# Performance work log

Measured on AMD Instinct MI355X. Metric: run time of the kernel, lower is better.

Reference implementation:

```python
import jax, jax.numpy as jnp
from jax import lax
import numpy as np

D_MODEL = 1024
BATCH = 16
SEQ = 256
DEPTH = 2
DEC_BATCH = 4
DEC_SEQ = 2048
PAST_LEN = 512

GRID_W = 64
HEAD_DIM = 64
H_A = 8
KVH_A = 2
H_B = 4
H_C = 4
WINDOW = 128
BLOCK = 128
NA_ROWS = 8
NA_COLS = 16
ROPE_BASE = 10000.0
N_EXPERTS = 16
CAPACITY_FACTOR = 2
D_FF = 1024
LN_EPS = 1e-6


F32 = jnp.float32


def _split_sizes():
    qa, kva = H_A * HEAD_DIM, KVH_A * HEAD_DIM
    b, c = H_B * HEAD_DIM, H_C * HEAD_DIM
    return [qa, kva, kva, b, b, b, c, c, c, c]


def _layernorm(x, g, b):
    xf = x.astype(F32)
    mu = xf.mean(-1, keepdims=True)
    var = jnp.square(xf - mu).mean(-1, keepdims=True)
    return ((xf - mu) * lax.rsqrt(var + LN_EPS) * g.astype(F32) + b.astype(F32)).astype(x.dtype)


def _modulation(cond, w, b):
    m = jax.nn.silu(cond) @ w + b
    return [p[:, None, :] for p in jnp.split(m, 6, axis=-1)]


def _project(h, w_in):
    bsz, L = h.shape[:2]
    pts = np.cumsum(_split_sizes())[:-1].tolist()
    qa, ka, va, qb, kb, vb, qc, kc, vc, gc = jnp.split(h @ w_in, pts, axis=-1)
    hd = lambda t, n: t.reshape(bsz, L, n, HEAD_DIM)
    return (hd(qa, H_A), hd(ka, KVH_A), hd(va, KVH_A), hd(qb, H_B), hd(kb, H_B), hd(vb, H_B),
            hd(qc, H_C), hd(kc, H_C), hd(vc, H_C), gc)


def _axial_rope(x):
    L = x.shape[1]
    t = np.arange(L)
    row, col = t // GRID_W, t % GRID_W
    half = HEAD_DIM // 2
    inv = 1.0 / (ROPE_BASE ** (np.arange(0, half, 2) / half))

    def rot(xp, pos):
        ang = jnp.asarray(pos[:, None] * inv[None, :], F32)
        cos, sin = jnp.cos(ang)[None, :, None, :], jnp.sin(ang)[None, :, None, :]
        x1, x2 = jnp.split(xp.astype(F32), 2, axis=-1)
        return jnp.concatenate([x1 * cos - x2 * sin, x1 * sin + x2 * cos], -1)

    xr, xc = jnp.split(x, 2, axis=-1)
    return jnp.concatenate([rot(xr, row), rot(xc, col)], -1).astype(x.dtype)


def _to_blocks(x):
    bsz, L = x.shape[:2]
    return jnp.moveaxis(x.reshape(bsz, L // BLOCK, BLOCK, *x.shape[2:]), 1, 0)


def _from_blocks(x):
    x = jnp.moveaxis(x, 0, 1)
    return x.reshape(x.shape[0], -1, *x.shape[3:])


def _gqa_attn(q, k, v, mask=None, sink=None):
    bsz, Q, H, d = q.shape
    kvh = k.shape[2]
    g = H // kvh
    qg = q.reshape(bsz, Q, kvh, g, d)
    s = jnp.einsum('bqhgd,bkhd->bhgqk', qg, k).astype(F32) * (d ** -0.5)
    if mask is not None:
        s = jnp.where(mask, s, -jnp.inf)
    m = s.max(-1, keepdims=True)
    if sink is not None:
        sk = sink.astype(F32).reshape(kvh, g, 1, 1)
        m = jnp.maximum(m, sk)
    p = jnp.exp(s - m)
    den = p.sum(-1, keepdims=True)
    if sink is not None:
        den = den + jnp.exp(sk - m)
    o = jnp.einsum('bhgqk,bkhd->bqhgd', (p / den).astype(v.dtype), v)
    return o.reshape(bsz, Q, H, d)


def _ctx_attn(q, k, v, sink=None):
    out = lax.map(lambda qb: _gqa_attn(qb, k, v, None, sink), _to_blocks(q))
    return _from_blocks(out)


def _window_attn_latent(q, k, v, kc, vc, sink):
    bsz, L = q.shape[:2]
    nb = L // BLOCK
    Lc = kc.shape[1]

    def windows(t):
        tb = jnp.pad(t, [(0, 0), (BLOCK, BLOCK), (0, 0), (0, 0)]).reshape(bsz, nb + 2, BLOCK, *t.shape[2:])
        return jnp.moveaxis(jnp.concatenate([tb[:, :-2], tb[:, 1:-1], tb[:, 2:]], axis=2), 1, 0)

    qi = np.arange(nb)[:, None, None] * BLOCK + np.arange(BLOCK)[None, :, None]
    kj = np.arange(nb)[:, None, None] * BLOCK - BLOCK + np.arange(3 * BLOCK)[None, None, :]
    band = (np.abs(qi - kj) <= WINDOW) & (kj >= 0) & (kj < L)
    full = jnp.asarray(np.concatenate([band, np.ones((nb, BLOCK, Lc), bool)], -1))

    def blk(args):
        qb, kb, vb, mb = args
        return _gqa_attn(qb, jnp.concatenate([kb, kc], 1), jnp.concatenate([vb, vc], 1), mb, sink)

    out = lax.map(blk, (_to_blocks(q), windows(k), windows(v), full))
    return _from_blocks(out)


def _na_indices(L):
    rows = L // GRID_W
    kh, kw = min(NA_ROWS, rows), min(NA_COLS, GRID_W)
    t = np.arange(L)
    r, c = t // GRID_W, t % GRID_W
    rs = np.clip(r - kh // 2, 0, rows - kh)
    cs = np.clip(c - kw // 2, 0, GRID_W - kw)
    kr = rs[:, None, None] + np.arange(kh)[None, :, None]
    kc = cs[:, None, None] + np.arange(kw)[None, None, :]
    kr, kc = np.broadcast_arrays(kr, kc)
    idx = (kr * GRID_W + kc).reshape(L, kh * kw)
    dr = (kr - r[:, None, None]).reshape(L, -1) + NA_ROWS - 1
    dc = (kc - c[:, None, None]).reshape(L, -1) + NA_COLS - 1
    return idx, dr, dc


def _na_latent(q, k, v, kc, vc, rpb):
    bsz, L, H, d = q.shape
    nb = L // BLOCK
    idx, dr, dc = _na_indices(L)
    K = idx.shape[1]
    bias = jnp.moveaxis(rpb[:, dr, dc].reshape(H, nb, BLOCK, K), 1, 0)
    scale = d ** -0.5

    def blk(args):
        qb, ib, bb = args
        kn, vn = k[:, ib], v[:, ib]
        s_nb = jnp.einsum('bqhd,bqkhd->bhqk', qb, kn).astype(F32) * scale + bb.astype(F32)
        s_cx = jnp.einsum('bqhd,bkhd->bhqk', qb, kc).astype(F32) * scale
        p = jax.nn.softmax(jnp.concatenate([s_nb, s_cx], -1), axis=-1).astype(v.dtype)
        return (jnp.einsum('bhqk,bqkhd->bqhd', p[..., :K], vn)
                + jnp.einsum('bhqk,bkhd->bqhd', p[..., K:], vc))

    out = lax.map(blk, (_to_blocks(q), jnp.asarray(idx.reshape(nb, BLOCK, K), jnp.int32), bias))
    return _from_blocks(out)


def _retention_dir(q, k, v, log_gamma, s0):
    j = np.arange(BLOCK).astype(np.float32)
    rel = j[:, None] - j[None, :]
    lg = log_gamma.astype(F32)
    dmat = jnp.where(jnp.asarray(rel >= 0), jnp.exp(lg[:, None, None] * np.maximum(rel, 0.0)), 0.0)
    xi = jnp.exp(lg[None, :] * (j[:, None] + 1.0))
    zeta = jnp.exp(lg[None, :] * (BLOCK - 1.0 - j)[:, None])
    g_chunk = jnp.exp(lg * BLOCK)

    def step(S, args):
        qc, kc, vc = args
        inner = jnp.einsum('bhij,bjhe->bihe', jnp.einsum('bihd,bjhd->bhij', qc, kc) * dmat, vc)
        cross = jnp.einsum('bihd,bhde->bihe', qc, S) * xi[None, :, :, None]
        S = S * g_chunk[None, :, None, None] + jnp.einsum('bjhd,bjhe->bhde', kc * zeta[None, :, :, None], vc)
        return S, inner + cross

    S, out = lax.scan(step, s0.astype(F32), (_to_blocks(q), _to_blocks(k), _to_blocks(v)))
    return _from_blocks(out), S


def _retention(q, k, v, lg, s0_f, s0_b):
    qf, kf, vf = q.astype(F32), k.astype(F32) * (HEAD_DIM ** -0.5), v.astype(F32)
    of, sf = _retention_dir(qf, kf, vf, lg[0], s0_f)
    ob, sb = _retention_dir(qf[:, ::-1], kf[:, ::-1], vf[:, ::-1], lg[1], s0_b)
    return of + ob[:, ::-1], sf, sb


def _retention_out(o, g, gn_w):
    mu = o.mean(-1, keepdims=True)
    var = jnp.square(o - mu).mean(-1, keepdims=True)
    on = ((o - mu) * lax.rsqrt(var + LN_EPS)).reshape(*g.shape) * gn_w.astype(F32)
    return (jax.nn.silu(g.astype(F32)) * on).astype(g.dtype)


def _mixer_context(h, w_in, w_out, sink, lg, gn_w):
    bsz, L = h.shape[:2]
    qa, ka, va, qb, kb, vb, qc, kc, vc, gc = _project(h, w_in)
    oa = _ctx_attn(qa, ka, va, sink)
    ob = _ctx_attn(qb, kb, vb)
    z = jnp.zeros((bsz, H_C, HEAD_DIM, HEAD_DIM), F32)
    oc, sf, sb = _retention(qc, kc, vc, lg, z, z)
    cat = jnp.concatenate([oa.reshape(bsz, L, -1), ob.reshape(bsz, L, -1), _retention_out(oc, gc, gn_w)], -1)
    return cat @ w_out, (ka, va, kb, vb, jnp.stack([sf, sb], 1))


def _mixer_latent(h, cak, cav, cbk, cbv, cst, w_in, w_out, sink, rpb, lg, gn_w):
    bsz, L = h.shape[:2]
    qa, ka, va, qb, kb, vb, qc, kc, vc, gc = _project(h, w_in)
    oa = _window_attn_latent(_axial_rope(qa), _axial_rope(ka), va, cak, cav, sink)
    ob = _na_latent(qb, kb, vb, cbk, cbv, rpb)
    oc, _, _ = _retention(qc, kc, vc, lg, cst[:, 0], cst[:, 1])
    cat = jnp.concatenate([oa.reshape(bsz, L, -1), ob.reshape(bsz, L, -1), _retention_out(oc, gc, gn_w)], -1)
    return cat @ w_out


def _expert_choice(h, w_router, w_gate_up, w_down):
    n = h.shape[1]
    cap = CAPACITY_FACTOR * n // N_EXPERTS
    aff = jax.nn.softmax((h @ w_router).astype(F32), axis=-1)
    gate, idx = lax.top_k(jnp.swapaxes(aff, 1, 2), cap)

    def per_request(hb, ib, gb):
        xe = hb[ib]
        a, b = jnp.split(jnp.einsum('ecd,edf->ecf', xe, w_gate_up), 2, axis=-1)
        ye = jnp.einsum('ecf,efd->ecd', jax.nn.silu(a) * b, w_down) * gb[..., None].astype(hb.dtype)
        return jnp.zeros_like(hb).at[ib.reshape(-1)].add(ye.reshape(-1, hb.shape[-1]))

    return jax.vmap(per_request)(h, idx, gate)


def setup_inputs(seed: int = 0) -> dict:
    key = jax.random.key(seed)
    ks = jax.random.split(key, 26)
    beta = (8 * DEPTH) ** -0.25
    d_in = sum(_split_sizes())
    nrm = lambda k, shape, s=1.0: jax.random.normal(k, shape, F32) * s
    dec0 = jnp.asarray(np.log(-np.log(1.0 - 2.0 ** (-5.0 - np.arange(H_C)))), F32)
    return {
        "x_prompt": nrm(ks[0], (BATCH, SEQ, D_MODEL)),
        "x_sample": nrm(ks[1], (DEC_BATCH, DEC_SEQ, D_MODEL)),
        "cache_attn_a_k": nrm(ks[2], (DEC_BATCH, DEPTH, PAST_LEN, KVH_A, HEAD_DIM)),
        "cache_attn_a_v": nrm(ks[3], (DEC_BATCH, DEPTH, PAST_LEN, KVH_A, HEAD_DIM)),
        "cache_attn_b_k": nrm(ks[4], (DEC_BATCH, DEPTH, PAST_LEN, H_B, HEAD_DIM)),
        "cache_attn_b_v": nrm(ks[5], (DEC_BATCH, DEPTH, PAST_LEN, H_B, HEAD_DIM)),
        "state_ret": nrm(ks[6], (DEC_BATCH, DEPTH, 2, H_C, HEAD_DIM, HEAD_DIM)),
        "c": nrm(ks[7], (DEC_BATCH, D_MODEL)),
        "c_ctx": nrm(ks[8], (D_MODEL,)),
        "w_ada": nrm(ks[9], (DEPTH, D_MODEL, 6 * D_MODEL), 0.5 * D_MODEL ** -0.5),
        "b_ada": nrm(ks[10], (DEPTH, 6 * D_MODEL), 0.01),
        "w_in": nrm(ks[11], (DEPTH, D_MODEL, d_in), D_MODEL ** -0.5),
        "w_out": nrm(ks[12], (DEPTH, D_MODEL, D_MODEL), beta * D_MODEL ** -0.5),
        "attn_sink": nrm(ks[13], (DEPTH, H_A), 0.5),
        "na_rpb": nrm(ks[14], (DEPTH, H_B, 2 * NA_ROWS - 1, 2 * NA_COLS - 1), 0.5),
        "ret_decay": jnp.broadcast_to(dec0, (DEPTH, 2, H_C)) + nrm(ks[15], (DEPTH, 2, H_C), 0.05),
        "ret_gn": 1.0 + nrm(ks[16], (DEPTH, H_C * HEAD_DIM), 0.02),
        "ln1_g": 1.0 + nrm(ks[17], (DEPTH, D_MODEL), 0.02),
        "ln1_b": nrm(ks[18], (DEPTH, D_MODEL), 0.01),
        "ln2_g": 1.0 + nrm(ks[19], (DEPTH, D_MODEL), 0.02),
        "ln2_b": nrm(ks[20], (DEPTH, D_MODEL), 0.01),
# ... rest of the reference not shown
```

## Files before the change

kernel.hip:

```cpp
#include <hip/hip_runtime.h>
#include <hip/hip_cooperative_groups.h>
#include <cstdio>
namespace cg = cooperative_groups;

#define DI __device__ __forceinline__
typedef short bf16x8 __attribute__((ext_vector_type(8)));
typedef float f32x16 __attribute__((ext_vector_type(16)));
typedef __bf16 bf2_t __attribute__((ext_vector_type(2)));
typedef float f2_t __attribute__((ext_vector_type(2)));
typedef unsigned short u16;
typedef unsigned u32x4 __attribute__((ext_vector_type(4)));
typedef float f32x4 __attribute__((ext_vector_type(4)));
typedef float f32x2 __attribute__((ext_vector_type(2)));

#define MFMA(a, b, c) __builtin_amdgcn_mfma_f32_32x32x16_bf16((a), (b), (c), 0, 0, 0)

#define PROBE 0
constexpr int NTOK = 12288;
constexpr int NCTX = 4096;
constexpr int DM = 1024;
constexpr int DIN = 2560;
constexpr int LDT = 72;
constexpr int LDT2 = 136;
constexpr int NROWS_E = 1536;
// ... 59 lines not shown
    }                                                                                 \
  } while (0)
struct GBar { unsigned* bar; unsigned x, nloc, nx; };
DI void gbar_complete(unsigned* bar, unsigned x, unsigned& nloc, unsigned& nx) {
  const unsigned G = gridDim.x;
  unsigned sum, cnt, mine, sp = 0u;
  for (;;) {
    sum = 0u; cnt = 0u; mine = 0u;
#pragma unroll
    for (unsigned j = 0; j < 16; ++j) {
      const unsigned c = xb_ld(&bar[XB_XCNT(j)]);
      sum += c; cnt += (c > 0u) ? 1u : 0u; mine = (j == x) ? c : mine;
    }
    if (sum == G) break;
    __builtin_amdgcn_s_sleep(1);
    if ((++sp & 255u) == 0u) {
      if (xb_ld(&bar[XB_TMO])) break;
      if (sp > XB_SPIN_CAP) { atomicAdd(&bar[XB_TMO], 1u); break; }
    }
  }
  nloc = mine > 0u ? mine : 1u;
  nx = cnt > 0u ? cnt : 1u;
}
DI void gbar(GBar& b) {
  asm volatile("s_waitcnt vmcnt(0)" ::: "memory");
  __syncthreads();
  if (threadIdx.x == 0) {
    unsigned* bar = b.bar;
    __builtin_amdgcn_s_waitcnt(0);
    if (b.nloc == 0u) gbar_complete(bar, b.x, b.nloc, b.nx);
    const unsigned nloc = b.nloc, nx = b.nx;
    const unsigned old = xb_add(&bar[XB_XSUB(b.x)], 1u);
    const unsigned gen = old / nloc;
    if (old + 1u == (gen + 1u) * nloc) {
      __builtin_amdgcn_fence(__ATOMIC_RELEASE, "agent");
      asm volatile("s_waitcnt vmcnt(0)" ::: "memory");
      const unsigned og = xb_add(&bar[XB_TOP], 1u);
      const unsigned tg = og / nx;
      if (og + 1u == (tg + 1u) * nx) xb_add(&bar[XB_TOPGEN], 1u);
      else XB_SPIN(xb_ld(&bar[XB_TOPGEN]) == tg, bar);
      __builtin_amdgcn_fence(__ATOMIC_ACQUIRE, "agent");
      xb_add(&bar[XB_XGEN(b.x)], 1u);
      asm volatile("s_waitcnt vmcnt(0)" ::: "memory");
    } else {
      XB_SPIN(xb_ld(&bar[XB_XGEN(b.x)]) == gen, bar);
      __builtin_amdgcn_fence(__ATOMIC_ACQUIRE, "agent");
      asm volatile("s_waitcnt vmcnt(0)" ::: "memory");
    }
  }
  __syncthreads();
}

template <class Setup, class Epi>
DI void gemm_phase(char* smem, int s0, int s_end, int s_step, Setup setup, int ldb, Epi epi) {
  if (s0 >= s_end) return;
  u16* sA0 = (u16*)smem;
  u16* sB0 = sA0 + 128 * LDT;
  u16* sA1 = sB0 + 128 * LDT;
  u16* sB1 = sA1 + 128 * LDT;
  const int tid = otid(), lane = tid & 63, w = tid >> 6, r = lane & 31, h = lane >> 5;
  const int a_r0 = tid >> 3, a_c = (tid & 7) * 8;
  const int b_n4 = tid & 31, b_kq = tid >> 5;
  const u16 *apb0, *apb1, *apb2, *apb3;
  const float* bp;
  setup(s0, a_r0, a_c, b_n4, b_kq, apb0, apb1, apb2, apb3, bp);

  u32x4 pa0, pa1, pa2, pa3;
  f32x4 pb[8];

#define G_LOAD(KT)                                                                       \
  {                                                                                      \
    const int k0_ = (KT) * 64;                                                           \
    pa0 = *(const u32x4*)(apb0 + k0_);                                                   \
    pa1 = *(const u32x4*)(apb1 + k0_);                                                   \
    pa2 = *(const u32x4*)(apb2 + k0_);                                                   \
    pa3 = *(const u32x4*)(apb3 + k0_);                                                   \
    _Pragma("unroll") for (int i_ = 0; i_ < 8; ++i_) pb[i_] = *(const f32x4*)(bp + (size_t)(k0_ + i_) * ldb); \
  }
#define G_STAGE(SA, SBB)                                                                 \
  {                                                                                      \
    *(u32x4*)&SA[(a_r0)*LDT + a_c] = pa0;                                                \
    *(u32x4*)&SA[(a_r0 + 32) * LDT + a_c] = pa1;                                         \
    *(u32x4*)&SA[(a_r0 + 64) * LDT + a_c] = pa2;                                         \
    *(u32x4*)&SA[(a_r0 + 96) * LDT + a_c] = pa3;                                         \
    _Pragma("unroll") for (int j_ = 0; j_ < 4; ++j_) {                                   \
      u32x4 pk_;                                                                         \
      pk_.x = pack2(pb[0][j_], pb[1][j_]);                                               \
      pk_.y = pack2(pb[2][j_], pb[3][j_]);                                               \
      pk_.z = pack2(pb[4][j_], pb[5][j_]);                                               \
      pk_.w = pack2(pb[6][j_], pb[7][j_]);                                               \
      *(u32x4*)&SBB[(j_ * 32 + b_n4) * LDT + b_kq * 8] = pk_;                            \
    }                                                                                    \
  }
  const int aoff = (w * 32 + r) * LDT + 8 * h, boff = r * LDT + 8 * h;
#define G_FRAG(BUF, SA, SBB, KS)                                                         \
  {                                                                                      \
    fa[BUF] = *(const bf16x8*)(SA + aoff + (KS) * 16);                                   \
    fb[BUF][0] = *(const bf16x8*)(SBB + boff + (KS) * 16);                               \
    fb[BUF][1] = *(const bf16x8*)(SBB + boff + 32 * LDT + (KS) * 16);                    \
    fb[BUF][2] = *(const bf16x8*)(SBB + boff + 64 * LDT + (KS) * 16);                    \
    fb[BUF][3] = *(const bf16x8*)(SBB + boff + 96 * LDT + (KS) * 16);                    \
  }
#define G_MFMA(BUF)                                                                      \
  {                                                                                      \
    acc[0] = MFMA(fa[BUF], fb[BUF][0], acc[0]);                                          \
    acc[1] = MFMA(fa[BUF], fb[BUF][1], acc[1]);                                          \
    acc[2] = MFMA(fa[BUF], fb[BUF][2], acc[2]);                                          \
// ... 8 lines not shown
    SB();                                                                                \
    G_MFMA(0);                                                                           \
    SB();                                                                                \
    G_FRAG(0, SA, SBB, 2);                                                               \
    SB();                                                                                \
    G_MFMA(1);                                                                           \
    SB();                                                                                \
    G_FRAG(1, SA, SBB, 3);                                                               \
    SB();                                                                                \
    G_MFMA(0);                                                                           \
    SB();                                                                                \
    G_MFMA(1);                                                                           \
    SB();                                                                                \
  }

  G_LOAD(0);
  __syncthreads();
#pragma unroll 1
  for (int s = s0; s < s_end; s += s_step) {
    f32x16 acc[4];
#pragma unroll
    for (int a = 0; a < 4; ++a)
#pragma unroll
      for (int i = 0; i < 16; ++i) acc[a][i] = 0.f;
    const int sn = s + s_step;
    const bool has_next = sn < s_end;
    const u16 *n0 = apb0, *n1 = apb1, *n2 = apb2, *n3 = apb3;
    const float* nbp = bp;
    if (has_next) setup(sn, a_r0, a_c, b_n4, b_kq, n0, n1, n2, n3, nbp);
#pragma unroll 1
    for (int kt = 0; kt < 16; kt += 2) {
      G_STAGE(sA0, sB0);
      __syncthreads();
      G_LOAD(kt + 1);
      G_COMPUTE(sA0, sB0);
      G_STAGE(sA1, sB1);
      __syncthreads();
      {
        int kn = kt + 2;
        if (kt == 14) { apb0 = n0; apb1 = n1; apb2 = n2; apb3 = n3; bp = nbp; kn = 0; }
        G_LOAD(kn);
      }
      G_COMPUTE(sA1, sB1);
    }
    epi(s, acc, w, r, h);
  }
  __syncthreads();
#undef G_LOAD
#undef G_STAGE
#undef G_COMPUTE
#undef G_FRAG
#undef G_MFMA
}

DI void load4x4(const void* base, int stride, bool isf32, int rq, int c4, float v[4][4]) {
  if (isf32) {
#pragma unroll
    for (int i = 0; i < 4; ++i) {
      const float4 x = *(const float4*)((const float*)base + (size_t)(4 * rq + i) * stride + 4 * c4);
      v[i][0] = x.x; v[i][1] = x.y; v[i][2] = x.z; v[i][3] = x.w;
    }
  } else {
#pragma unroll
    for (int i = 0; i < 4; ++i) {
      const uint2 x = *(const uint2*)((const u16*)base + (size_t)(4 * rq + i) * stride + 4 * c4);
      v[i][0] = bflo(x.x); v[i][1] = bfhi(x.x); v[i][2] = bflo(x.y); v[i][3] = bfhi(x.y);
    }
  }
}
DI void store_n(u16* dst, int ld, int row0, int rq, int c4, const float v[4][4]) {
#pragma unroll
  for (int i = 0; i < 4; ++i) {
    uint2 pk = {pack2(v[i][0], v[i][1]), pack2(v[i][2], v[i][3])};
    *(uint2*)&dst[(row0 + 4 * rq + i) * ld + 4 * c4] = pk;
  }
}
DI void store_t(u16* dst, int ld, int col0, int rq, int c4, const float v[4][4], const float s[4]) {
#pragma unroll
  for (int j = 0; j < 4; ++j) {
    uint2 pk = {pack2(v[0][j] * s[0], v[1][j] * s[1]), pack2(v[2][j] * s[2], v[3][j] * s[3])};
    *(uint2*)&dst[(4 * c4 + j) * ld + col0 + 4 * rq] = pk;
  }
}

template <class TileSrc, class BiasF, class TMode>
DI void attn_core(char* smem, const u16* qbase, int ntiles, TileSrc src, BiasF biasf, TMode tmode, float m_init, bool has_sink, u16* obase) {
  u16* sK = (u16*)smem;
  u16* sVT = sK + 64 * LDT;
  const int tid = otid(), lane = tid & 63, w = tid >> 6, r = lane & 31, h = lane >> 5;
  const int rq = tid >> 4, c4 = tid & 15;
  const int ql = w * 32 + r;
  bf16x8 qf[4];
#pragma unroll
  for (int ks = 0; ks < 4; ++ks) qf[ks] = *(const bf16x8*)(qbase + (size_t)ql * DIN + ks * 16 + 8 * h);
  f32x16 O[2];
#pragma unroll
  for (int d = 0; d < 2; ++d)
#pragma unroll
    for (int i = 0; i < 16; ++i) O[d][i] = 0.f;
  float m = m_init, lsum = (has_sink && h == 0) ? 1.f : 0.f;
  const float one4[4] = {1.f, 1.f, 1.f, 1.f};

  u32x4 kraw[4], vraw[4];
#pragma unroll
  for (int i = 0; i < 4; ++i) { kraw[i] = (u32x4){0u, 0u, 0u, 0u}; vraw[i] = (u32x4){0u, 0u, 0u, 0u}; }
  bool cur_f32 = false, nxt_f32 = false;
// ... 153 lines not shown
      const double inv = 1.0 / pow(10000.0, (double)j / 16.0);
      const float ang = (float)((double)pos * inv);
      p.ROPE[idx] = cosf(ang);
      p.ROPE[1024 + idx] = sinf(ang);
    }
  }
  float* scond = (float*)smem;
  for (int item = blockIdx.x; item < 768; item += gridDim.x) {
    const int l = item / 384, ks = (item / 24) % 16, jb = item % 24;
    __syncthreads();
    for (int idx = tid; idx < 320; idx += 256) {
      const int c = idx / 64, k = ks * 64 + (idx & 63);
      const float v = (c == 0) ? p.c_ctx[k] : p.c[(c - 1) * DM + k];
      scond[idx] = silu(v);
    }
    __syncthreads();
    const int j = jb * 256 + tid;
    const float* wp = p.w_ada + ((size_t)l * DM + ks * 64) * 6144 + j;
    float a[5] = {0.f, 0.f, 0.f, 0.f, 0.f};
#pragma unroll 8
    for (int k = 0; k < 64; ++k) {
      const float wv = wp[(size_t)k * 6144];
#pragma unroll
      for (int c = 0; c < 5; ++c) a[c] += scond[c * 64 + k] * wv;
    }
    const float bias = (ks == 0) ? p.b_ada[l * 6144 + j] : 0.f;
#pragma unroll
    for (int c = 0; c < 5; ++c) unsafeAtomicAdd(&p.MOD[(l * 5 + c) * 6144 + j], a[c] + bias);
  }
}

DI int cond_of(int T) { return T < NCTX ? 0 : 1 + ((T - NCTX) >> 11); }

DI void phase0b(const Params& p) {
  const int tid = otid(), lane = tid & 63, w = tid >> 6;
  for (int T = blockIdx.x * 4 + w; T < NTOK; T += gridDim.x * 4) {
    const float* mod = p.MOD + (size_t)cond_of(T) * 6144;
    const float* xr = (T < NCTX) ? (p.x_prompt + (size_t)T * DM) : (p.x_sample + (size_t)(T - NCTX) * DM);
#pragma unroll
    for (int i = 0; i < 4; ++i) {
      const int k = 256 * i + 4 * lane;
      const float4 x = *(const float4*)(xr + k);
      const float4 sc = *(const float4*)(mod + 1024 + k), sh = *(const float4*)(mod + k);
      uint2 pk = {pack2(x.x * (1.f + sc.x) + sh.x, x.y * (1.f + sc.y) + sh.y), pack2(x.z * (1.f + sc.z) + sh.z, x.w * (1.f + sc.w) + sh.w)};
      *(uint2*)(p.H2 + (size_t)T * DM + k) = pk;
    }
  }
}

DI void phase1(const Params& p, char* smem, int l) {
  const float* W = p.w_in + (size_t)l * DM * DIN;
  const int xcd = blockIdx.x & 7, nloc = gridDim.x >> 3;
  auto setup = [&](int s, int ar0, int ac, int n4, int kq, const u16*& q0, const u16*& q1, const u16*& q2, const u16*& q3, const float*& bp) {
    const int tm = 12 * xcd + s % 12, tn = s / 12;
    const u16* ab = p.H2 + ((size_t)tm * 128 + ar0) * DM + ac;
    q0 = ab; q1 = ab + 32 * DM; q2 = ab + 64 * DM; q3 = ab + 96 * DM;
    bp = W + tn * 128 + 4 * n4 + (size_t)(kq * 8) * DIN;
  };
  auto epi = [&](int s, f32x16(&acc)[4], int w, int r, int h) {
    int hq = h;
    asm volatile("" : "+v"(hq));
    const int tm = 12 * xcd + s % 12, tn = s / 12;
    const int m0 = tm * 128, n0 = tn * 128;
    const bool lat = m0 >= NCTX;
    const bool rope = lat && (n0 < 640);
    const int n = n0 + 4 * r;
    const int q = (r >> 2) & 3;
#pragma unroll
    for (int i = 0; i < 16; ++i) {
      const int T = m0 + w * 32 + crow(i, hq);
      float v0 = acc[0][i], v1 = acc[1][i], v2 = acc[2][i], v3 = acc[3][i];
      if (rope) {
        const int t = (T - NCTX) & 2047;
        const int pos = (q < 2) ? (t >> 6) : (t & 63);
        const int jf = 4 * (r & 3);
        const float4 cs = *(const float4*)(p.ROPE + pos * 16 + jf), sn = *(const float4*)(p.ROPE + 1024 + pos * 16 + jf);
        const float o0 = __shfl_xor(v0, 4), o1 = __shfl_xor(v1, 4), o2 = __shfl_xor(v2, 4), o3 = __shfl_xor(v3, 4);
        if (q & 1) { v0 = o0 * sn.x + v0 * cs.x; v1 = o1 * sn.y + v1 * cs.y; v2 = o2 * sn.z + v2 * cs.z; v3 = o3 * sn.w + v3 * cs.w; }
        else { v0 = v0 * cs.x - o0 * sn.x; v1 = v1 * cs.y - o1 * sn.y; v2 = v2 * cs.z - o2 * sn.z; v3 = v3 * cs.w - o3 * sn.w; }
      }
      uint2 pk = {pack2(v0, v1), pack2(v2, v3)};
      *(uint2*)(p.QKV + (size_t)T * DIN + n) = pk;
      if (!lat) {
        const int b = T >> 8, t = T & 255;
        const float4 vv = {v0, v1, v2, v3};
        if (n0 == 512) *(float4*)(p.out + OFF_AK + ((size_t)(b * 2 + l) * 256 + t) * 128 + (n - 512)) = vv;
        else if (n0 == 640) *(float4*)(p.out + OFF_AV + ((size_t)(b * 2 + l) * 256 + t) * 128 + (n - 640)) = vv;
        else if (n0 == 1024 || n0 == 1152) *(float4*)(p.out + OFF_BK + ((size_t)(b * 2 + l) * 256 + t) * 256 + (n - 1024)) = vv;
        else if (n0 == 1280 || n0 == 1408) *(float4*)(p.out + OFF_BV + ((size_t)(b * 2 + l) * 256 + t) * 256 + (n - 1280)) = vv;
      }
      if ((i & 3) == 3) __builtin_amdgcn_sched_barrier(0);
    }
  };
  gemm_phase(smem, blockIdx.x >> 3, 240, nloc, setup, DIN, epi);
}

DI float ret_lg(const Params& p, int l, int dir, int head) { return -__expf(p.decay[(l * 2 + dir) * 4 + head]); }

DI size_t kvs_slot(int req, int head, int dir, int c) { return ((size_t)((req * 4 + head) * 2 + dir) * 16 + c) * 4096; }

DI void retkv_item(const Params& p, char* smem, int l, int req, int head, int c) {
  u16* sKTf = (u16*)smem;
  u16* sKTb = sKTf + 64 * LDT2;
  u16* sVT = sKTb + 64 * LDT2;
  const int tid = otid(), lane = tid & 63, w = tid >> 6, r = lane & 31, h = lane >> 5;
  const int rq = tid >> 4, c4 = tid & 15;
  const int T0 = (req < 16 ? req * 256 : NCTX + (req - 16) * 2048) + c * 128;
  const float lgf = ret_lg(p, l, 0, head), lgb = ret_lg(p, l, 1, head);
  const float one4[4] = {1.f, 1.f, 1.f, 1.f};
  __syncthreads();
#pragma unroll
  for (int half = 0; half < 2; ++half) {
    float v[4][4];
    float sf[4], sb[4];
#pragma unroll
    for (int i = 0; i < 4; ++i) {
      const int j = half * 64 + 4 * rq + i;
      sf[i] = 0.125f * __expf(lgf * (float)(127 - j));
      sb[i] = 0.125f * __expf(lgb * (float)j);
    }
    load4x4(p.QKV + (size_t)(T0 + half * 64) * DIN + 1792 + head * 64, DIN, false, rq, c4, v);
    store_t(sKTf, LDT2, half * 64, rq, c4, v, sf);
    store_t(sKTb, LDT2, half * 64, rq, c4, v, sb);
    load4x4(p.QKV + (size_t)(T0 + half * 64) * DIN + 2048 + head * 64, DIN, false, rq, c4, v);
    store_t(sVT, LDT2, half * 64, rq, c4, v, one4);
  }
  __syncthreads();
  const int dir = w >> 1, mt = w & 1;
  const u16* sKT = dir ? sKTb : sKTf;
  f32x16 acc[2];
#pragma unroll
  for (int nt = 0; nt < 2; ++nt)
#pragma unroll
    for (int i = 0; i < 16; ++i) acc[nt][i] = 0.f;
#pragma unroll
  for (int ks = 0; ks < 8; ++ks) {
    const bf16x8 fa = *(const bf16x8*)&sKT[(mt * 32 + r) * LDT2 + ks * 16 + 8 * h];
#pragma unroll
    for (int nt = 0; nt < 2; ++nt) {
      const bf16x8 fb = *(const bf16x8*)&sVT[(nt * 32 + r) * LDT2 + ks * 16 + 8 * h];
      acc[nt] = MFMA(fa, fb, acc[nt]);
    }
  }
  float* dst = p.KVS + kvs_slot(req, head, dir, c);
#pragma unroll
  for (int nt = 0; nt < 2; ++nt)
#pragma unroll
// ... 239 lines not shown
    sum += __shfl_xor(sum, 32);
    const float mu = sum * (1.f / 64.f);
    float vs = 0.f;
#pragma unroll
    for (int d = 0; d < 2; ++d)
#pragma unroll
      for (int i = 0; i < 16; ++i) { const float t = O[d][i] - mu; vs += t * t; }
    vs += __shfl_xor(vs, 32);
    const float rstd = rsqrtf(vs * (1.f / 64.f) + 1e-6f);
    const u16* grow = p.QKV + (size_t)(T0 + qi) * DIN + 2304 + head * 64;
    const float* gnw = p.gn + l * 256 + head * 64;
    u16* orow = p.CAT + (size_t)(T0 + qi) * DM + 768 + head * 64;
#pragma unroll
    for (int d = 0; d < 2; ++d)
#pragma unroll
      for (int g = 0; g < 4; ++g) {
        const int e = d * 32 + 8 * g + 4 * h;
        const uint2 gr = *(const uint2*)(grow + e);
        const float4 gw = *(const float4*)(gnw + e);
        const float o0 = silu(bflo(gr.x)) * (O[d][4 * g + 0] - mu) * rstd * gw.x;
        const float o1 = silu(bfhi(gr.x)) * (O[d][4 * g + 1] - mu) * rstd * gw.y;
        const float o2 = silu(bflo(gr.y)) * (O[d][4 * g + 2] - mu) * rstd * gw.z;
        const float o3 = silu(bfhi(gr.y)) * (O[d][4 * g + 3] - mu) * rstd * gw.w;
        uint2 pk = {pack2(o0, o1), pack2(o2, o3)};
        *(uint2*)(orow + e) = pk;
      }
  }
}

DI void phase3(const Params& p, char* smem, int l, const float* xc, const float* xl) {
  const float* W = p.w_out + (size_t)l * DM * DM;
  const int xcd = blockIdx.x & 7, nloc = gridDim.x >> 3;
  auto setup = [&](int s, int ar0, int ac, int n4, int kq, const u16*& q0, const u16*& q1, const u16*& q2, const u16*& q3, const float*& bp) {
    const int tm = 12 * xcd + s % 12, tn = s / 12;
    const u16* ab = p.CAT + ((size_t)tm * 128 + ar0) * DM + ac;
    q0 = ab; q1 = ab + 32 * DM; q2 = ab + 64 * DM; q3 = ab + 96 * DM;
    bp = W + tn * 128 + 4 * n4 + (size_t)(kq * 8) * DM;
  };
  auto epi = [&](int s, f32x16(&acc)[4], int w, int r, int h) {
    int hq = h;
    asm volatile("" : "+v"(hq));
    const int tm = 12 * xcd + s % 12, tn = s / 12;
    const int m0 = tm * 128, n0 = tn * 128;
    const float* g1 = p.MOD + (size_t)(l * 5 + cond_of(m0)) * 6144 + 2048;
    const int n = n0 + 4 * r;
    const float4 g = *(const float4*)(g1 + n);
#pragma unroll
    for (int i = 0; i < 16; ++i) {
      const int ml = w * 32 + crow(i, hq);
      const float4 o = {g.x * acc[0][i], g.y * acc[1][i], g.z * acc[2][i], g.w * acc[3][i]};
      *(float4*)(p.PRE + (size_t)(m0 + ml) * DM + n) = o;
    }
  };
  gemm_phase(smem, blockIdx.x >> 3, 96, nloc, setup, DM, epi);
}

DI void phase4(const Params& p, char* smem, int l, const float* xc, const float* xl) {
  float* swr = (float*)smem;
  const int tid = otid(), lane = tid & 63, w = tid >> 6;
  __syncthreads();
  for (int idx = tid; idx < 4096; idx += 256) {
    const float4 x = *(const float4*)(p.w_router + (size_t)l * DM * 16 + idx * 4);
    const int k = idx >> 2, e = (idx & 3) * 4;
    swr[(e + 0) * DM + k] = x.x; swr[(e + 1) * DM + k] = x.y; swr[(e + 2) * DM + k] = x.z; swr[(e + 3) * DM + k] = x.w;
  }
  __syncthreads();
  const float* lg = p.ln1g + l * DM;
  const float* lb = p.ln1b + l * DM;
  for (int T = blockIdx.x * 4 + w; T < NTOK; T += gridDim.x * 4) {
    const float* mod = p.MOD + (size_t)(l * 5 + cond_of(T)) * 6144;
    const float* xrow = (T < NCTX) ? (xc + (size_t)T * DM) : (xl + (size_t)(T - NCTX) * DM);
    float4 x[4];
    float s = 0.f;
#pragma unroll
    for (int i = 0; i < 4; ++i) {
      const float4 pr = *(const float4*)(p.PRE + (size_t)T * DM + 256 * i + 4 * lane);
      const float4 xi = *(const float4*)(xrow + 256 * i + 4 * lane);
      x[i].x = ALPHA * xi.x + pr.x; x[i].y = ALPHA * xi.y + pr.y; x[i].z = ALPHA * xi.z + pr.z; x[i].w = ALPHA * xi.w + pr.w;
      s += x[i].x + x[i].y + x[i].z + x[i].w;
    }
    const float mu = wave_sum(s) * (1.f / 1024.f);
    float vs = 0.f;
#pragma unroll
    for (int i = 0; i < 4; ++i) {
      x[i].x -= mu; x[i].y -= mu; x[i].z -= mu; x[i].w -= mu;
      vs += x[i].x * x[i].x + x[i].y * x[i].y + x[i].z * x[i].z + x[i].w * x[i].w;
    }
    const float rstd = rsqrtf(wave_sum(vs) * (1.f / 1024.f) + 1e-6f);
#pragma unroll
    for (int i = 0; i < 4; ++i) {
      const int k = 256 * i + 4 * lane;
      const float4 g = *(const float4*)(lg + k), bb = *(const float4*)(lb + k);
      float4 y;
      y.x = x[i].x * rstd * g.x + bb.x; y.y = x[i].y * rstd * g.y + bb.y; y.z = x[i].z * rstd * g.z + bb.z; y.w = x[i].w * rstd * g.w + bb.w;
      *(float4*)(p.X + (size_t)T * DM + k) = y;
      const float4 sc = *(const float4*)(mod + 4096 + k), sh = *(const float4*)(mod + 3072 + k);
      float4 hh;
      hh.x = y.x * (1.f + sc.x) + sh.x; hh.y = y.y * (1.f + sc.y) + sh.y; hh.z = y.z * (1.f + sc.z) + sh.z; hh.w = y.w * (1.f + sc.w) + sh.w;
      uint2 pk = {pack2(hh.x, hh.y), pack2(hh.z, hh.w)};
      *(uint2*)(p.H2 + (size_t)T * DM + k) = pk;
      x[i] = hh;
    }
    float a16[16];
#pragma unroll
    for (int e = 0; e < 16; ++e) {
      float a = 0.f;
#pragma unroll
// ... 98 lines not shown
      __syncthreads();
      hist[tid] = 0u;
      __syncthreads();
#pragma unroll
      for (int q = 0; q < 8; ++q)
        if (q < per && (key[q] & mask) == prefix) atomicAdd(&hist[(key[q] >> shift) & 255u], 1u);
      __syncthreads();
      const unsigned hv = hist[tid];
      unsigned total;
      const unsigned incl = block_incl_scan(hv, wsum, lane, w, total);
      const unsigned above = total - incl;
      if (above < remaining && remaining <= above + hv) { bc[0] = (unsigned)tid; bc[1] = remaining - above; }
      __syncthreads();
      const unsigned bsel = bc[0];
      remaining = bc[1];
      prefix |= bsel << shift;
      mask |= 0xFFu << shift;
    }
    const unsigned thr = prefix;
    unsigned ceq = 0u;
#pragma unroll
    for (int q = 0; q < 8; ++q) ceq += (q < per && key[q] == thr) ? 1u : 0u;
    unsigned tot;
    unsigned eq_before = block_incl_scan(ceq, wsum, lane, w, tot) - ceq;
    unsigned selmask = 0u, nsel = 0u;
#pragma unroll
    for (int q = 0; q < 8; ++q) {
      if (q < per) {
        const bool eq = key[q] == thr;
        const bool sel = (key[q] > thr) || (eq && eq_before < remaining);
        eq_before += eq ? 1u : 0u;
        selmask |= sel ? (1u << q) : 0u;
        nsel += sel ? 1u : 0u;
      }
    }
    unsigned row = block_incl_scan(nsel, wsum, lane, w, tot) - nsel;
#pragma unroll
    for (int q = 0; q < 8; ++q) {
      if (q < per && ((selmask >> q) & 1u)) {
        const int tok = base + tid * per + q;
        const int rr = e * NROWS_E + rowbase + (int)row;
        p.SELTOK[rr] = tok;
        p.SELGATE[rr] = __uint_as_float(key[q]);
        p.INV[(size_t)tok * 16 + e] = rr;
        ++row;
      }
    }
  }
}

DI void phase6(const Params& p, char* smem, int l) {
  const int xcd = blockIdx.x & 7, nloc = gridDim.x >> 3;
  auto setup = [&](int s, int ar0, int ac, int n4, int kq, const u16*& q0, const u16*& q1, const u16*& q2, const u16*& q3, const float*& bp) {
    const int e = 2 * xcd + s / 192, rem = s % 192, tn = rem / 12, tm = rem % 12;
    const int* tok = p.SELTOK + e * NROWS_E + tm * 128 + ar0;
    q0 = p.H2 + (size_t)tok[0] * DM + ac; q1 = p.H2 + (size_t)tok[32] * DM + ac;
    q2 = p.H2 + (size_t)tok[64] * DM + ac; q3 = p.H2 + (size_t)tok[96] * DM + ac;
    bp = p.w_gu + ((size_t)l * 16 + e) * DM * 2048 + ((n4 >> 4) & 1) * 1024 + tn * 64 + 4 * (n4 & 15) + (size_t)(kq * 8) * 2048;
  };
  auto epi = [&](int s, f32x16(&acc)[4], int w, int r, int h) {
    int hq = h;
    asm volatile("" : "+v"(hq));
    const int e = 2 * xcd + s / 192, rem = s % 192, tn = rem / 12, tm = rem % 12;
    const int m0 = tm * 128, f0 = tn * 64;
    u16* act = p.ACT + ((size_t)e * NROWS_E + m0) * DM;
#pragma unroll
    for (int i = 0; i < 16; ++i) {
      const int ml = w * 32 + crow(i, hq);
      const float a0 = acc[0][i], a1 = acc[1][i], a2 = acc[2][i], a3 = acc[3][i];
      const float u0 = __shfl_xor(a0, 16), u1 = __shfl_xor(a1, 16), u2 = __shfl_xor(a2, 16), u3 = __shfl_xor(a3, 16);
      if (r < 16) {
        uint2 pk = {pack2(silu(a0) * u0, silu(a1) * u1), pack2(silu(a2) * u2, silu(a3) * u3)};
        *(uint2*)(act + (size_t)ml * DM + f0 + 4 * r) = pk;
      }
      if ((i & 3) == 3) __builtin_amdgcn_sched_barrier(0);
    }
  };
  gemm_phase(smem, blockIdx.x >> 3, 384, nloc, setup, 2048, epi);
}

DI void phase7(const Params& p, char* smem, int l, u16* FF) {
  const int xcd = blockIdx.x & 7, nloc = gridDim.x >> 3;
  auto setup = [&](int s, int ar0, int ac, int n4, int kq, const u16*& q0, const u16*& q1, const u16*& q2, const u16*& q3, const float*& bp) {
    const int e = 2 * xcd + s / 96, rem = s % 96, tn = rem / 12, tm = rem % 12;
    const u16* ab = p.ACT + ((size_t)e * NROWS_E + tm * 128 + ar0) * DM + ac;
    q0 = ab; q1 = ab + 32 * DM; q2 = ab + 64 * DM; q3 = ab + 96 * DM;
    bp = p.w_down + ((size_t)l * 16 + e) * DM * DM + tn * 128 + 4 * n4 + (size_t)(kq * 8) * DM;
  };
  auto epi = [&](int s, f32x16(&acc)[4], int w, int r, int h) {
    int hq = h;
    asm volatile("" : "+v"(hq));
    const int e = 2 * xcd + s / 96, rem = s % 96, tn = rem / 12, tm = rem % 12;
    const int m0 = tm * 128, n0 = tn * 128;
    const float* gate = p.SELGATE + e * NROWS_E + m0;
#pragma unroll
    for (int i = 0; i < 16; ++i) {
      const int ml = w * 32 + crow(i, hq);
      const float g = gate[ml];
      uint2 pk = {pack2(g * acc[0][i], g * acc[1][i]), pack2(g * acc[2][i], g * acc[3][i])};
      *(uint2*)(FF + ((size_t)e * NROWS_E + m0 + ml) * DM + n0 + 4 * r) = pk;
      if ((i & 3) == 3) __builtin_amdgcn_sched_barrier(0);
    }
  };
  gemm_phase(smem, blockIdx.x >> 3, 192, nloc, setup, DM, epi);
}

DI void phase8(const Params& p, int l, float* dst, bool write_h) {
  const int tid = otid(), lane = tid & 63, w = tid >> 6;
  const float* lg = p.ln2g + l * DM;
  const float* lb = p.ln2b + l * DM;
  for (int T = blockIdx.x * 4 + w; T < NTOK; T += gridDim.x * 4) {
    const float* g2 = p.MOD + (size_t)(l * 5 + cond_of(T)) * 6144 + 5120;
    const float* modn = p.MOD + (size_t)(5 + cond_of(T)) * 6144;
    float4 x[4], ff[4];
#pragma unroll
    for (int i = 0; i < 4; ++i) ff[i] = make_float4(0.f, 0.f, 0.f, 0.f);
    const int myinv = p.INV[(size_t)T * 16 + (lane & 15)];
#pragma unroll 1
    for (int e = 0; e < 16; ++e) {
      const int row = __shfl(myinv, e);
      if (row >= 0) {
#pragma unroll
        for (int i = 0; i < 4; ++i) {
          const uint2 y = *(const uint2*)(p.YE + (size_t)row * DM + 256 * i + 4 * lane);
          ff[i].x += bflo(y.x); ff[i].y += bfhi(y.x); ff[i].z += bflo(y.y); ff[i].w += bfhi(y.y);
        }
      }
    }
    float s = 0.f;
#pragma unroll
    for (int i = 0; i < 4; ++i) {
      const int k = 256 * i + 4 * lane;
      const float4 a = *(const float4*)(p.X + (size_t)T * DM + k);
      const float4 f = ff[i];
      const float4 g = *(const float4*)(g2 + k);
      x[i].x = ALPHA * a.x + g.x * f.x; x[i].y = ALPHA * a.y + g.y * f.y; x[i].z = ALPHA * a.z + g.z * f.z; x[i].w = ALPHA * a.w + g.w * f.w;
      s += x[i].x + x[i].y + x[i].z + x[i].w;
    }
    const float mu = wave_sum(s) * (1.f / 1024.f);
    float vs = 0.f;
#pragma unroll
    for (int i = 0; i < 4; ++i) {
      x[i].x -= mu; x[i].y -= mu; x[i].z -= mu; x[i].w -= mu;
      vs += x[i].x * x[i].x + x[i].y * x[i].y + x[i].z * x[i].z + x[i].w * x[i].w;
    }
    const float rstd = rsqrtf(wave_sum(vs) * (1.f / 1024.f) + 1e-6f);
#pragma unroll
    for (int i = 0; i < 4; ++i) {
      const int k = 256 * i + 4 * lane;
      const float4 g = *(const float4*)(lg + k), bb = *(const float4*)(lb + k);
      float4 y;
      y.x = x[i].x * rstd * g.x + bb.x; y.y = x[i].y * rstd * g.y + bb.y; y.z = x[i].z * rstd * g.z + bb.z; y.w = x[i].w * rstd * g.w + bb.w;
      *(float4*)(dst + (size_t)T * DM + k) = y;
      if (write_h) {
        const float4 sc = *(const float4*)(modn + 1024 + k), sh = *(const float4*)(modn + k);
        uint2 pk = {pack2(y.x * (1.f + sc.x) + sh.x, y.y * (1.f + sc.y) + sh.y), pack2(y.z * (1.f + sc.z) + sh.z, y.w * (1.f + sc.w) + sh.w)};
        *(uint2*)(p.H2 + (size_t)T * DM + k) = pk;
// ... 89 lines not shown
```

Measured before the change: 1.568 ms.

## Use 256x128 GEMM tiles with K-step 32 for QKV and expert GEMMs

Adds a new GEMM routine with a 256-row by 128-column output tile, each wave computing 2x4 MFMA blocks over K-steps of 32 instead of 64. The QKV projection and both expert SwiGLU GEMMs move to it, while the output projection keeps the old 128x128 routine. The larger M tile raises reuse of the fp32 weight tile, which is converted to bf16 on staging, and halves the number of output tiles. The SwiGLU epilogue is also rewritten so every lane stores one packed pair. In exchange, each wave holds more accumulators and there are fewer tiles to spread across the blocks, which can hurt load balance.

```diff
diff --git a/kernel.hip b/kernel.hip
--- a/kernel.hip
+++ b/kernel.hip
@@ -135,7 +135,7 @@
 }
 
 template <class Setup, class Epi>
-DI void gemm_phase(char* smem, int s0, int s_end, int s_step, Setup setup, int ldb, Epi epi) {
+DI void gemm_phase128(char* smem, int s0, int s_end, int s_step, Setup setup, int ldb, Epi epi) {
   if (s0 >= s_end) return;
   u16* sA0 = (u16*)smem;
   u16* sB0 = sA0 + 128 * LDT;
@@ -250,6 +250,118 @@
 #undef G_FRAG
 #undef G_MFMA
 }
+#undef SB
+
+template <bool CONTIG, class Setup, class Epi>
+DI void gemm_phase(char* smem, int s0, int s_end, int s_step, Setup setup, int ldb, Epi epi) {
+  asm volatile("" : "+s"(s_end));
+  if (s0 >= s_end) return;
+  constexpr int LDK = 40;
+  u16* sA0 = (u16*)smem;
+  u16* sB0 = sA0 + 256 * LDK;
+  u16* sA1 = sB0 + 128 * LDK;
+  u16* sB1 = sA1 + 256 * LDK;
+  const int tid = otid(), lane = tid & 63, w = tid >> 6, r = lane & 31, h = lane >> 5;
+  const int a_r0 = tid >> 2, a_c = (tid & 3) * 8;
+  const int b_n4 = tid & 31, b_kq = tid >> 5;
+  const u16 *apb0, *apb1, *apb2, *apb3;
+  const float* bp;
+  setup(s0, a_r0, a_c, b_n4, b_kq, apb0, apb1, apb2, apb3, bp);
+
+  u32x4 pa0, pa1, pa2, pa3;
+  f32x4 pb[4];
+
+#define G_LOAD(KT)                                                                       \
+  {                                                                                      \
+    const int k0_ = (KT) * 32;                                                           \
+    pa0 = *(const u32x4*)(apb0 + k0_);                                                   \
+    pa1 = *(const u32x4*)((CONTIG ? apb0 + 64 * DM : apb1) + k0_);                       \
+    pa2 = *(const u32x4*)((CONTIG ? apb0 + 128 * DM : apb2) + k0_);                      \
+    pa3 = *(const u32x4*)((CONTIG ? apb0 + 192 * DM : apb3) + k0_);                      \
+    _Pragma("unroll") for (int i_ = 0; i_ < 4; ++i_) pb[i_] = *(const f32x4*)(bp + (size_t)(k0_ + i_) * ldb); \
+  }
+#define G_STAGE(SA, SBB)                                                                 \
+  {                                                                                      \
+    *(u32x4*)&SA[(a_r0)*LDK + a_c] = pa0;                                                \
+    *(u32x4*)&SA[(a_r0 + 64) * LDK + a_c] = pa1;                                         \
+    *(u32x4*)&SA[(a_r0 + 128) * LDK + a_c] = pa2;                                        \
+    *(u32x4*)&SA[(a_r0 + 192) * LDK + a_c] = pa3;                                        \
+    _Pragma("unroll") for (int j_ = 0; j_ < 4; ++j_) {                                   \
+      uint2 pk_;                                                                         \
+      pk_.x = pack2(pb[0][j_], pb[1][j_]);                                               \
+      pk_.y = pack2(pb[2][j_], pb[3][j_]);                                               \
+      *(uint2*)&SBB[(j_ * 32 + b_n4) * LDK + b_kq * 4] = pk_;                            \
+    }                                                                                    \
+  }
+  const int aoff = (w * 64 + r) * LDK + 8 * h, boff = r * LDK + 8 * h;
+#define G_FRAG(FA, FB, SA, SBB, KS)                                                      \
+  {                                                                                      \
+    FA[0] = *(const bf16x8*)(SA + aoff + (KS) * 16);                                     \
+    FA[1] = *(const bf16x8*)(SA + aoff + 32 * LDK + (KS) * 16);                          \
+    FB[0] = *(const bf16x8*)(SBB + boff + (KS) * 16);                                    \
+    FB[1] = *(const bf16x8*)(SBB + boff + 32 * LDK + (KS) * 16);                         \
+    FB[2] = *(const bf16x8*)(SBB + boff + 64 * LDK + (KS) * 16);                         \
+    FB[3] = *(const bf16x8*)(SBB + boff + 96 * LDK + (KS) * 16);                         \
+  }
+#define G_MFMA(FA, FB)                                                                   \
+  {                                                                                      \
+    _Pragma("unroll") for (int mt_ = 0; mt_ < 2; ++mt_)                                  \
+    _Pragma("unroll") for (int nt_ = 0; nt_ < 4; ++nt_) acc[mt_][nt_] = MFMA(FA[mt_], FB[nt_], acc[mt_][nt_]); \
+  }
+#define SB() __builtin_amdgcn_sched_barrier(0)
+#define G_COMPUTE(SA, SBB)                                                               \
+  {                                                                                      \
+    bf16x8 fa0[2], fb0[4];                                                               \
+    G_FRAG(fa0, fb0, SA, SBB, 0);                                                        \
+    SB();                                                                                \
+    G_MFMA(fa0, fb0);                                                                    \
+    SB();                                                                                \
+    G_FRAG(fa0, fb0, SA, SBB, 1);                                                        \
+    SB();                                                                                \
+    G_MFMA(fa0, fb0);                                                                    \
+    SB();                                                                                \
+  }
+
+  G_LOAD(0);
+  __syncthreads();
+#pragma unroll 1
+  for (int s = s0; s < s_end; s += s_step) {
+    f32x16 acc[2][4];
+#pragma unroll
+    for (int a = 0; a < 2; ++a)
+#pragma unroll
+      for (int b = 0; b < 4; ++b)
+#pragma unroll
+        for (int i = 0; i < 16; ++i) acc[a][b][i] = 0.f;
+    const int sn = s + s_step;
+    const bool has_next = sn < s_end;
+    const u16 *n0 = apb0, *n1 = apb1, *n2 = apb2, *n3 = apb3;
+    const float* nbp = bp;
+    if (has_next) setup(sn, a_r0, a_c, b_n4, b_kq, n0, n1, n2, n3, nbp);
+#pragma unroll 1
+    for (int kt = 0; kt < 32; kt += 2) {
+      G_STAGE(sA0, sB0);
+      __syncthreads();
+      G_LOAD(kt + 1);
+      G_COMPUTE(sA0, sB0);
+      G_STAGE(sA1, sB1);
+      __syncthreads();
+      {
+        int kn = kt + 2;
+        if (kt == 30) { apb0 = n0; apb1 = n1; apb2 = n2; apb3 = n3; bp = nbp; kn = 0; }
+        G_LOAD(kn);
+      }
+      G_COMPUTE(sA1, sB1);
+    }
+    epi(s, acc, w, r, h);
+  }
+  __syncthreads();
+#undef G_LOAD
+#undef G_STAGE
+#undef G_COMPUTE
+#undef G_FRAG
+#undef G_MFMA
+}
 
 DI void load4x4(const void* base, int stride, bool isf32, int rq, int c4, float v[4][4]) {
   if (isf32) {
@@ -509,24 +621,26 @@
   const float* W = p.w_in + (size_t)l * DM * DIN;
   const int xcd = blockIdx.x & 7, nloc = gridDim.x >> 3;
   auto setup = [&](int s, int ar0, int ac, int n4, int kq, const u16*& q0, const u16*& q1, const u16*& q2, const u16*& q3, const float*& bp) {
-    const int tm = 12 * xcd + s % 12, tn = s / 12;
-    const u16* ab = p.H2 + ((size_t)tm * 128 + ar0) * DM + ac;
-    q0 = ab; q1 = ab + 32 * DM; q2 = ab + 64 * DM; q3 = ab + 96 * DM;
-    bp = W + tn * 128 + 4 * n4 + (size_t)(kq * 8) * DIN;
+    const int tm = 6 * xcd + s % 6, tn = s / 6;
+    const u16* ab = p.H2 + ((size_t)tm * 256 + ar0) * DM + ac;
+    q0 = ab; q1 = ab + 64 * DM; q2 = ab + 128 * DM; q3 = ab + 192 * DM;
+    bp = W + tn * 128 + 4 * n4 + (size_t)(kq * 4) * DIN;
   };
-  auto epi = [&](int s, f32x16(&acc)[4], int w, int r, int h) {
+  auto epi = [&](int s, f32x16(&acc)[2][4], int w, int r, int h) {
     int hq = h;
     asm volatile("" : "+v"(hq));
-    const int tm = 12 * xcd + s % 12, tn = s / 12;
-    const int m0 = tm * 128, n0 = tn * 128;
+    const int tm = 6 * xcd + s % 6, tn = s / 6;
+    const int m0 = tm * 256, n0 = tn * 128;
     const bool lat = m0 >= NCTX;
     const bool rope = lat && (n0 < 640);
     const int n = n0 + 4 * r;
     const int q = (r >> 2) & 3;
 #pragma unroll
+    for (int mt = 0; mt < 2; ++mt)
+#pragma unroll
     for (int i = 0; i < 16; ++i) {
-      const int T = m0 + w * 32 + crow(i, hq);
-      float v0 = acc[0][i], v1 = acc[1][i], v2 = acc[2][i], v3 = acc[3][i];
+      const int T = m0 + w * 64 + mt * 32 + crow(i, hq);
+      float v0 = acc[mt][0][i], v1 = acc[mt][1][i], v2 = acc[mt][2][i], v3 = acc[mt][3][i];
       if (rope) {
         const int t = (T - NCTX) & 2047;
         const int pos = (q < 2) ? (t >> 6) : (t & 63);
@@ -549,7 +663,7 @@
       if ((i & 3) == 3) __builtin_amdgcn_sched_barrier(0);
     }
   };
-  gemm_phase(smem, blockIdx.x >> 3, 240, nloc, setup, DIN, epi);
+  gemm_phase<true>(smem, blockIdx.x >> 3, 120, nloc, setup, DIN, epi);
 }
 
 DI float ret_lg(const Params& p, int l, int dir, int head) { return -__expf(p.decay[(l * 2 + dir) * 4 + head]); }
@@ -895,7 +1009,7 @@
       *(float4*)(p.PRE + (size_t)(m0 + ml) * DM + n) = o;
     }
   };
-  gemm_phase(smem, blockIdx.x >> 3, 96, nloc, setup, DM, epi);
+  gemm_phase128(smem, blockIdx.x >> 3, 96, nloc, setup, DM, epi);
 }
 
 DI void phase4(const Params& p, char* smem, int l, const float* xc, const float* xl) {
@@ -1100,57 +1214,62 @@
 DI void phase6(const Params& p, char* smem, int l) {
   const int xcd = blockIdx.x & 7, nloc = gridDim.x >> 3;
   auto setup = [&](int s, int ar0, int ac, int n4, int kq, const u16*& q0, const u16*& q1, const u16*& q2, const u16*& q3, const float*& bp) {
-    const int e = 2 * xcd + s / 192, rem = s % 192, tn = rem / 12, tm = rem % 12;
-    const int* tok = p.SELTOK + e * NROWS_E + tm * 128 + ar0;
-    q0 = p.H2 + (size_t)tok[0] * DM + ac; q1 = p.H2 + (size_t)tok[32] * DM + ac;
-    q2 = p.H2 + (size_t)tok[64] * DM + ac; q3 = p.H2 + (size_t)tok[96] * DM + ac;
-    bp = p.w_gu + ((size_t)l * 16 + e) * DM * 2048 + ((n4 >> 4) & 1) * 1024 + tn * 64 + 4 * (n4 & 15) + (size_t)(kq * 8) * 2048;
+    const int e = 2 * xcd + s / 96, rem = s % 96, tn = rem / 6, tm = rem % 6;
+    const int* tok = p.SELTOK + e * NROWS_E + tm * 256 + ar0;
+    q0 = p.H2 + (size_t)tok[0] * DM + ac; q1 = p.H2 + (size_t)tok[64] * DM + ac;
+    q2 = p.H2 + (size_t)tok[128] * DM + ac; q3 = p.H2 + (size_t)tok[192] * DM + ac;
+    bp = p.w_gu + ((size_t)l * 16 + e) * DM * 2048 + ((n4 >> 4) & 1) * 1024 + tn * 64 + 4 * (n4 & 15) + (size_t)(kq * 4) * 2048;
   };
-  auto epi = [&](int s, f32x16(&acc)[4], int w, int r, int h) {
+  auto epi = [&](int s, f32x16(&acc)[2][4], int w, int r, int h) {
     int hq = h;
     asm volatile("" : "+v"(hq));
-    const int e = 2 * xcd + s / 192, rem = s % 192, tn = rem / 12, tm = rem % 12;
-    const int m0 = tm * 128, f0 = tn * 64;
+    const int e = 2 * xcd + s / 96, rem = s % 96, tn = rem / 6, tm = rem % 6;
+    const int m0 = tm * 256, f0 = tn * 64;
     u16* act = p.ACT + ((size_t)e * NROWS_E + m0) * DM;
 #pragma unroll
+    for (int mt = 0; mt < 2; ++mt)
+#pragma unroll
     for (int i = 0; i < 16; ++i) {
-      const int ml = w * 32 + crow(i, hq);
-      const float a0 = acc[0][i], a1 = acc[1][i], a2 = acc[2][i], a3 = acc[3][i];
-      const float u0 = __shfl_xor(a0, 16), u1 = __shfl_xor(a1, 16), u2 = __shfl_xor(a2, 16), u3 = __shfl_xor(a3, 16);
-      if (r < 16) {
-        uint2 pk = {pack2(silu(a0) * u0, silu(a1) * u1), pack2(silu(a2) * u2, silu(a3) * u3)};
-        *(uint2*)(act + (size_t)ml * DM + f0 + 4 * r) = pk;
-      }
+      const int ml = w * 64 + mt * 32 + crow(i, hq);
+      const float a0 = acc[mt][0][i], a1 = acc[mt][1][i], a2 = acc[mt][2][i], a3 = acc[mt][3][i];
+      const bool lo = r < 16;
+      const float s0 = lo ? a2 : a0, s1 = lo ? a3 : a1;
+      const float r0 = __shfl_xor(s0, 16), r1 = __shfl_xor(s1, 16);
+      const float g0 = lo ? a0 : r0, g1 = lo ? a1 : r1;
+      const float v0 = lo ? r0 : a2, v1 = lo ? r1 : a3;
+      *(unsigned*)(act + (size_t)ml * DM + f0 + 4 * (r & 15) + (lo ? 0 : 2)) = pack2(silu(g0) * v0, silu(g1) * v1);
       if ((i & 3) == 3) __builtin_amdgcn_sched_barrier(0);
     }
   };
-  gemm_phase(smem, blockIdx.x >> 3, 384, nloc, setup, 2048, epi);
+  gemm_phase<false>(smem, blockIdx.x >> 3, 192, nloc, setup, 2048, epi);
 }
 
 DI void phase7(const Params& p, char* smem, int l, u16* FF) {
   const int xcd = blockIdx.x & 7, nloc = gridDim.x >> 3;
   auto setup = [&](int s, int ar0, int ac, int n4, int kq, const u16*& q0, const u16*& q1, const u16*& q2, const u16*& q3, const float*& bp) {
-    const int e = 2 * xcd + s / 96, rem = s % 96, tn = rem / 12, tm = rem % 12;
-    const u16* ab = p.ACT + ((size_t)e * NROWS_E + tm * 128 + ar0) * DM + ac;
-    q0 = ab; q1 = ab + 32 * DM; q2 = ab + 64 * DM; q3 = ab + 96 * DM;
-    bp = p.w_down + ((size_t)l * 16 + e) * DM * DM + tn * 128 + 4 * n4 + (size_t)(kq * 8) * DM;
+    const int e = 2 * xcd + s / 48, rem = s % 48, tn = rem / 6, tm = rem % 6;
+    const u16* ab = p.ACT + ((size_t)e * NROWS_E + tm * 256 + ar0) * DM + ac;
+    q0 = ab; q1 = ab + 64 * DM; q2 = ab + 128 * DM; q3 = ab + 192 * DM;
+    bp = p.w_down + ((size_t)l * 16 + e) * DM * DM + tn * 128 + 4 * n4 + (size_t)(kq * 4) * DM;
   };
-  auto epi = [&](int s, f32x16(&acc)[4], int w, int r, int h) {
+  auto epi = [&](int s, f32x16(&acc)[2][4], int w, int r, int h) {
     int hq = h;
     asm volatile("" : "+v"(hq));
-    const int e = 2 * xcd + s / 96, rem = s % 96, tn = rem / 12, tm = rem % 12;
-    const int m0 = tm * 128, n0 = tn * 128;
+    const int e = 2 * xcd + s / 48, rem = s % 48, tn = rem / 6, tm = rem % 6;
+    const int m0 = tm * 256, n0 = tn * 128;
     const float* gate = p.SELGATE + e * NROWS_E + m0;
 #pragma unroll
+    for (int mt = 0; mt < 2; ++mt)
+#pragma unroll
     for (int i = 0; i < 16; ++i) {
-      const int ml = w * 32 + crow(i, hq);
+      const int ml = w * 64 + mt * 32 + crow(i, hq);
       const float g = gate[ml];
-      uint2 pk = {pack2(g * acc[0][i], g * acc[1][i]), pack2(g * acc[2][i], g * acc[3][i])};
+      uint2 pk = {pack2(g * acc[mt][0][i], g * acc[mt][1][i]), pack2(g * acc[mt][2][i], g * acc[mt][3][i])};
       *(uint2*)(FF + ((size_t)e * NROWS_E + m0 + ml) * DM + n0 + 4 * r) = pk;
       if ((i & 3) == 3) __builtin_amdgcn_sched_barrier(0);
     }
   };
-  gemm_phase(smem, blockIdx.x >> 3, 192, nloc, setup, DM, epi);
+  gemm_phase<true>(smem, blockIdx.x >> 3, 96, nloc, setup, DM, epi);
 }
 
 DI void phase8(const Params& p, int l, float* dst, bool write_h) {
```

Result: faster. 1.468 ms (-6.4%).
